# Performance work log

Measured on AMD Instinct MI355X. Metric: run time of the kernel, lower is better.

## Reference

```python
"""Hybrid autoregressive decoder trunk with four interleaved token mixers.

Layer i uses token mixer (i mod 4) alone and is followed by a dense squared-ReLU MLP:
  0: chunked spatial-gating MLP (gMLP style, causal 128x128 position mixing per channel group)
  1: short gated convolution (LFM2 style, B * conv3(C * h))
  2: multi-scale causal pooling (PoolFormer style, windows 2/4/8/16 per channel group)
  3: DSA sparse attention (lightning indexer -> top-k -> gathered MLA-style latent MQA attention)
Pre-RMSNorm before every sub-layer, plain residual adds, final RMSNorm. NoPE.

Inputs: x (BATCH, SEQ, D_MODEL) float32 plus per-layer weights (leading dim = number of
layers of that mixer type). Output: (BATCH, SEQ, D_MODEL).
"""
import jax, jax.numpy as jnp
from jax import lax

D_MODEL = 1024
BATCH = 16
SEQ = 4096
DEPTH = 4

N_MIXERS = 4
EPS = 1e-6
D_FF = 4 * D_MODEL

A_CHUNK = 128
A_GROUPS = 8
A_WIDTH = D_MODEL
A_GDIM = A_WIDTH // A_GROUPS

B_WIDTH = D_MODEL
B_KSIZE = 3

C_WINDOWS = (2, 4, 8, 16)
C_GROUPS = len(C_WINDOWS)
C_GDIM = D_MODEL // C_GROUPS

D_HEADS = 16
D_LAT = 128
D_VDIM = D_MODEL // D_HEADS
D_IDX_HEADS = 8
D_IDX_DIM = 64
D_TOPK_MAX = 256
D_QBLOCK = 128
D_SPLITS = (D_HEADS * D_LAT,
            D_HEADS * D_LAT + D_LAT,
            D_HEADS * D_LAT + D_LAT + D_IDX_HEADS * D_IDX_DIM,
            D_HEADS * D_LAT + D_LAT + D_IDX_HEADS * D_IDX_DIM + D_IDX_DIM)
D_IN_COLS = D_SPLITS[-1] + D_IDX_HEADS


def _type_counts():
    return [sum(1 for i in range(DEPTH) if i % N_MIXERS == m) for m in range(N_MIXERS)]


def rmsnorm(x, g):
    xf = x.astype(jnp.float32)
    y = xf * lax.rsqrt(jnp.mean(xf * xf, axis=-1, keepdims=True) + EPS)
    return (y * g.astype(jnp.float32)).astype(x.dtype)


def mixer_chunked_sgu(h, w_in, v_g, w_s, b_s, w_out):
    bsz, L, _ = h.shape
    z = jax.nn.gelu(h @ w_in)
    u, v = jnp.split(z, 2, axis=-1)
    v = rmsnorm(v, v_g)
    n = L // A_CHUNK
    v = v.reshape(bsz, n, A_CHUNK, A_GROUPS, A_GDIM)
    causal = jnp.tril(jnp.ones((A_CHUNK, A_CHUNK), dtype=bool))
    ws = jnp.where(causal[None], w_s, jnp.zeros_like(w_s)).astype(v.dtype)
    s = jnp.einsum('gts,bnsgc->bntgc', ws, v) + b_s.T.astype(v.dtype)[None, None, :, :, None]
    s = s.reshape(bsz, L, A_WIDTH)
    return (u * s) @ w_out


def mixer_short_conv(h, w_in, conv_w, w_out):
    bg, cg, hv = jnp.split(h @ w_in, 3, axis=-1)
    z = cg * hv
    y = lax.conv_general_dilated(z, conv_w.astype(z.dtype), window_strides=(1,),
                                 padding=[(B_KSIZE - 1, 0)],
                                 dimension_numbers=('NWC', 'WIO', 'NWC'),
                                 feature_group_count=B_WIDTH)
    return (bg * y) @ w_out


def mixer_multiscale_pool(h, w_in, w_grp, scale):
    bsz, L, _ = h.shape
    z = h @ w_in
    zf = z.astype(jnp.float32).reshape(bsz, L, C_GROUPS, C_GDIM)
    cs = jnp.cumsum(zf, axis=1)
    cs = jnp.concatenate([jnp.zeros_like(cs[:, :1]), cs], axis=1)
    t = jnp.arange(L)
    pooled = []
    for g, w in enumerate(C_WINDOWS):
        lo = jnp.maximum(t + 1 - w, 0)
        seg = cs[:, 1:, g] - cs[:, lo, g]
        cnt = (t + 1 - lo).astype(jnp.float32)
        pooled.append(seg / cnt[None, :, None])
    pooled = jnp.stack(pooled, axis=2) - zf
    y = jnp.einsum('blgc,gcd->blgd', pooled.astype(z.dtype), w_grp)
    return y.reshape(bsz, L, D_MODEL) * scale


def mixer_dsa(h, w_in, kv_g, w_uv, w_out):
    bsz, L, _ = h.shape
    topk = min(D_TOPK_MAX, L // 4)
    q, c, qi, ki, wi = jnp.split(h @ w_in, list(D_SPLITS), axis=-1)
    q = q.reshape(bsz, L, D_HEADS, D_LAT)
    c = rmsnorm(c, kv_g)
    qi = qi.reshape(bsz, L, D_IDX_HEADS, D_IDX_DIM)
    wi = wi * (D_IDX_HEADS ** -0.5 * D_IDX_DIM ** -0.5)
    n_blk = L // D_QBLOCK
    key_pos = jnp.arange(L)

    def to_blocks(a):
        return a.reshape(bsz, n_blk, D_QBLOCK, *a.shape[2:]).swapaxes(0, 1)

    def block(args):
        qb, qib, wib, blk = args
        qpos = blk * D_QBLOCK + jnp.arange(D_QBLOCK)
        logits = jnp.einsum('bthd,bsd->bths', qib, ki)
        score = jnp.einsum('bths,bth->bts', jax.nn.relu(logits).astype(jnp.float32),
                           wib.astype(jnp.float32))
        causal = key_pos[None, :] <= qpos[:, None]
        score = jnp.where(causal[None], score, -jnp.inf)
        _, idx = lax.top_k(score, topk)
        kv_sel = jax.vmap(lambda cb, ib: cb[ib])(c, idx)
        valid = idx <= qpos[None, :, None]
        att = jnp.einsum('bthd,btkd->bthk', qb, kv_sel).astype(jnp.float32) * (D_LAT ** -0.5)
        att = jnp.where(valid[:, :, None, :], att, -jnp.inf)
        p = jax.nn.softmax(att, axis=-1).astype(c.dtype)
        return jnp.einsum('bthk,btkd->bthd', p, kv_sel)

    o = lax.map(block, (to_blocks(q), to_blocks(qi), to_blocks(wi), jnp.arange(n_blk)))
    o = o.swapaxes(0, 1).reshape(bsz, L, D_HEADS, D_LAT)
    o = jnp.einsum('blhc,hcv->blhv', o, w_uv).reshape(bsz, L, D_HEADS * D_VDIM)
    return o @ w_out


def channel_mlp(h, w1, w2):
    a = jax.nn.relu(h @ w1)
    return (a * a) @ w2


def setup_inputs(seed: int = 0) -> dict:
    key = jax.random.key(seed)
    ks = iter(jax.random.split(key, 32))
    nA, nB, nC, nD = _type_counts()
    f32 = jnp.float32

    def nrm(shape, scale):
        return jax.random.normal(next(ks), shape, f32) * scale

    def gain(shape):
        return 1.0 + 0.02 * jax.random.normal(next(ks), shape, f32)

    return {
        "x": jax.random.normal(next(ks), (BATCH, SEQ, D_MODEL), f32),
        "norm_mix_g": gain((DEPTH, D_MODEL)),
        "norm_mlp_g": gain((DEPTH, D_MODEL)),
        "final_g": gain((D_MODEL,)),
        "a_w_in": nrm((nA, D_MODEL, 2 * A_WIDTH), D_MODEL ** -0.5),
        "a_v_g": gain((nA, A_WIDTH)),
        "a_w_s": nrm((nA, A_GROUPS, A_CHUNK, A_CHUNK), A_CHUNK ** -0.5),
        "a_b_s": gain((nA, A_GROUPS, A_CHUNK)),
        "a_w_out": nrm((nA, A_WIDTH, D_MODEL), A_WIDTH ** -0.5),
        "b_w_in": nrm((nB, D_MODEL, 3 * B_WIDTH), D_MODEL ** -0.5),
        "b_conv_w": nrm((nB, B_KSIZE, 1, B_WIDTH), B_KSIZE ** -0.5),
        "b_w_out": nrm((nB, B_WIDTH, D_MODEL), B_WIDTH ** -0.5),
        "c_w_in": nrm((nC, D_MODEL, D_MODEL), D_MODEL ** -0.5),
        "c_w_grp": nrm((nC, C_GROUPS, C_GDIM, C_GDIM), C_GDIM ** -0.5),
        "c_scale": gain((nC, D_MODEL)),
        "d_w_in": nrm((nD, D_MODEL, D_IN_COLS), D_MODEL ** -0.5),
        "d_kv_g": gain((nD, D_LAT)),
        "d_w_uv": nrm((nD, D_HEADS, D_LAT, D_VDIM), D_LAT ** -0.5),
        "d_w_out": nrm((nD, D_HEADS * D_VDIM, D_MODEL), (D_HEADS * D_VDIM) ** -0.5),
        "mlp_w1": nrm((DEPTH, D_MODEL, D_FF), D_MODEL ** -0.5),
        "mlp_w2": nrm((DEPTH, D_FF, D_MODEL), D_FF ** -0.5),
    }


def reference(x, norm_mix_g, norm_mlp_g, final_g, a_w_in, a_v_g, a_w_s, a_b_s, a_w_out,
              b_w_in, b_conv_w, b_w_out, c_w_in, c_w_grp, c_scale,
              d_w_in, d_kv_g, d_w_uv, d_w_out, mlp_w1, mlp_w2):
    for i in range(DEPTH):
        m, j = i % N_MIXERS, i // N_MIXERS
        h = rmsnorm(x, norm_mix_g[i])
        if m == 0:
            y = mixer_chunked_sgu(h, a_w_in[j], a_v_g[j], a_w_s[j], a_b_s[j], a_w_out[j])
        elif m == 1:
            y = mixer_short_conv(h, b_w_in[j], b_conv_w[j], b_w_out[j])
        elif m == 2:
            y = mixer_multiscale_pool(h, c_w_in[j], c_w_grp[j], c_scale[j])
        else:
            y = mixer_dsa(h, d_w_in[j], d_kv_g[j], d_w_uv[j], d_w_out[j])
        x = x + y
        x = x + channel_mlp(rmsnorm(x, norm_mlp_g[i]), mlp_w1[i], mlp_w2[i])
    return rmsnorm(x, final_g)
```

## Files before the change

### kernel.hip

```cpp
#include <hip/hip_runtime.h>
#include <hip/hip_cooperative_groups.h>
#include <cstdio>
namespace cg = cooperative_groups;

#ifndef PROBE_DUP
#define PROBE_DUP 0
#endif
#ifndef TOPK_HIST
#define TOPK_HIST 1
#endif
#ifndef PROBE_TOPK
#define PROBE_TOPK 0
#endif
#define LAS __attribute__((address_space(3)))
typedef unsigned short bf16_t;
typedef short bf16x8 __attribute__((ext_vector_type(8)));
typedef float f32x4 __attribute__((ext_vector_type(4)));
typedef float f32x2 __attribute__((ext_vector_type(2)));
typedef unsigned u32x4 __attribute__((ext_vector_type(4)));
typedef unsigned u32x2 __attribute__((ext_vector_type(2)));
typedef unsigned short u16x4 __attribute__((ext_vector_type(4)));

constexpr int MTOK = 65536, DM = 1024, SEQ = 4096;
constexpr size_t MiB = 1ull << 20;
constexpr size_t WS_XB = 0;
constexpr size_t WS_BIG = 128 * MiB;
constexpr size_t WS_CN = 640 * MiB;
constexpr size_t WS_IDX = 656 * MiB;
constexpr size_t WS_SS = 800 * MiB;
constexpr size_t WS_BAR = 688 * MiB;
constexpr size_t WS_W = 692 * MiB;
constexpr size_t W_A_IN = WS_W + 0 * MiB, W_A_OUT = WS_W + 4 * MiB, W_A_S = WS_W + 6 * MiB, W_B_IN = WS_W + 7 * MiB, W_B_OUT = WS_W + 13 * MiB,
                 W_C_IN = WS_W + 15 * MiB, W_C_GRP = WS_W + 17 * MiB, W_D_IN = WS_W + 18 * MiB, W_D_COMB = WS_W + 24 * MiB, W_1 = WS_W + 28 * MiB, W_2 = WS_W + 60 * MiB;
constexpr int DSA_LD = 2816;
constexpr int LDS_BYTES = 131072 + 1024 + 8192 + 4096;
constexpr int NPHASE = 47;

struct Params {
    const float *x, *norm_mix_g, *norm_mlp_g, *final_g, *a_w_in, *a_v_g, *a_w_s, *a_b_s, *a_w_out, *b_w_in, *b_conv_w, *b_w_out, *c_w_in, *c_w_grp, *c_scale,
        *d_w_in, *d_kv_g, *d_w_uv, *d_w_out, *mlp_w1, *mlp_w2;
    float* out; unsigned char* ws; int ph_lo, ph_hi;
};

__device__ __forceinline__ unsigned cvt_pk_bf16(float lo, float hi) { unsigned r; asm volatile("v_cvt_pk_bf16_f32 %0, %1, %2" : "=v"(r) : "v"(lo), "v"(hi)); return r; }
__device__ __forceinline__ int opaque_tid(int wv) { int l; asm volatile("v_mbcnt_lo_u32_b32 %0, -1, 0\n\tv_mbcnt_hi_u32_b32 %0, -1, %0" : "=v"(l)); return wv * 64 + l; }
__device__ __forceinline__ float bflo(unsigned w) { return __uint_as_float(w << 16); }
__device__ __forceinline__ float bfhi(unsigned w) { return __uint_as_float(w & 0xffff0000u); }
__device__ __forceinline__ float wave_sum(float v) {
#pragma unroll
    for (int o = 32; o; o >>= 1) v += __shfl_xor(v, o);
    return v;
}
__device__ __forceinline__ float sum16(const float* p) { const f32x4 a = *(const f32x4*)p, b = *(const f32x4*)(p + 4), c = *(const f32x4*)(p + 8), d = *(const f32x4*)(p + 12);
    return (((a[0] + a[1]) + (a[2] + a[3])) + ((b[0] + b[1]) + (b[2] + b[3]))) + (((c[0] + c[1]) + (c[2] + c[3])) + ((d[0] + d[1]) + (d[2] + d[3]))); }
__device__ __forceinline__ float xrow16_max(float x) {
    auto s = __builtin_amdgcn_permlane16_swap(__float_as_uint(x), __float_as_uint(x), false, false);
    x = fmaxf(__uint_as_float(s[0]), __uint_as_float(s[1]));
    auto t = __builtin_amdgcn_permlane32_swap(__float_as_uint(x), __float_as_uint(x), false, false);
    return fmaxf(__uint_as_float(t[0]), __uint_as_float(t[1]));
}
__device__ __forceinline__ float xrow16_sum(float x) {
    auto s = __builtin_amdgcn_permlane16_swap(__float_as_uint(x), __float_as_uint(x), false, false);
    x = __uint_as_float(s[0]) + __uint_as_float(s[1]);
    auto t = __builtin_amdgcn_permlane32_swap(__float_as_uint(x), __float_as_uint(x), false, false);
    return __uint_as_float(t[0]) + __uint_as_float(t[1]);
}
__device__ __forceinline__ unsigned off_b(unsigned row, unsigned ch) { return 256u * row + 16u * (ch ^ (((row & 3) << 2) | ((row >> 2) & 3))); }
__device__ __forceinline__ bf16x8 tr_read2(unsigned a0, unsigned a1) {
    u16x4 lo, hi;
    asm volatile("ds_read_b64_tr_b16 %0, %2\n\tds_read_b64_tr_b16 %1, %3\n\ts_waitcnt lgkmcnt(0)" : "=&v"(lo), "=&v"(hi) : "v"(a0), "v"(a1) : "memory");
    bf16x8 r; r[0] = (short)lo[0]; r[1] = (short)lo[1]; r[2] = (short)lo[2]; r[3] = (short)lo[3]; r[4] = (short)hi[0]; r[5] = (short)hi[1]; r[6] = (short)hi[2]; r[7] = (short)hi[3];
    return r;
}
__device__ __forceinline__ void tr_read8(const unsigned (&a)[8], bf16x8 (&r)[4]) {
    u16x4 v0, v1, v2, v3, v4, v5, v6, v7;
    asm volatile("ds_read_b64_tr_b16 %0, %8\n\tds_read_b64_tr_b16 %1, %9\n\tds_read_b64_tr_b16 %2, %10\n\tds_read_b64_tr_b16 %3, %11\n\t"
                 "ds_read_b64_tr_b16 %4, %12\n\tds_read_b64_tr_b16 %5, %13\n\tds_read_b64_tr_b16 %6, %14\n\tds_read_b64_tr_b16 %7, %15\n\ts_waitcnt lgkmcnt(0)"
                 : "=&v"(v0), "=&v"(v1), "=&v"(v2), "=&v"(v3), "=&v"(v4), "=&v"(v5), "=&v"(v6), "=&v"(v7)
                 : "v"(a[0]), "v"(a[1]), "v"(a[2]), "v"(a[3]), "v"(a[4]), "v"(a[5]), "v"(a[6]), "v"(a[7]) : "memory");
    const u16x4 lo[4] = {v0, v2, v4, v6}, hi[4] = {v1, v3, v5, v7};
#pragma unroll
    for (int i = 0; i < 4; ++i) { r[i][0] = (short)lo[i][0]; r[i][1] = (short)lo[i][1]; r[i][2] = (short)lo[i][2]; r[i][3] = (short)lo[i][3]; r[i][4] = (short)hi[i][0]; r[i][5] = (short)hi[i][1]; r[i][6] = (short)hi[i][2]; r[i][7] = (short)hi[i][3]; }
}

namespace pg8 {
constexpr int BM = 256, BK = 64, HALF = 128, HTB = HALF * BK * 2, STAGE_BYTES = 8 * HTB, NXCD = 8, WGM = 8;
__device__ __forceinline__ int lds_byte(int r, int c) { const int st = (r >> 4) * 2 + (c >> 5), rr = r & 15, cc = c & 31, ob = rr * 64 + cc * 2; return st * 1024 + (ob ^ (((ob >> 9) & 1) << 5)); }
__device__ __forceinline__ void stage_rc(int b, int& R, int& C) { const int st = b / 1024, sb = b % 1024, swz = sb ^ (((sb >> 9) & 1) << 5); R = (st >> 1) * 16 + swz / 64; C = (st & 1) * 32 + (swz % 64) / 2; }
__device__ __forceinline__ int perm32(int rho) { const int n = rho >> 4, i = rho & 15; return 8 * (i >> 2) + 4 * n + (i & 3); }
struct Unit { int pm, pn; };
struct Gemm { const bf16_t* A; const bf16_t* Bt; int M, N, K, lda, apn; };
struct StaticOrder {
    int nM, nN, nwg, G, c;
    __device__ void init(int M, int N, int G_, int c_) { nM = M / BM; nN = N / BM; nwg = nM * nN; G = G_; c = c_; }
    __device__ bool next(int i, Unit& u) const {
        const long L = (long)i * G + c; if (L >= nwg) return false;
        int wgid = (int)L; { const int q = nwg / NXCD, r = nwg % NXCD, xcd = wgid % NXCD, off = wgid / NXCD; wgid = (xcd < r ? xcd * (q + 1) : r * (q + 1) + (xcd - r) * q) + off; }
        const int nig = WGM * nN, gid = wgid / nig, fm = gid * WGM, gsz = (nM - fm) < WGM ? (nM - fm) : WGM;
        u.pm = fm + ((wgid % nig) % gsz); u.pn = (wgid % nig) / gsz; return true;
    }
};

__device__ __forceinline__ float gelu_tanh(float x) {
    const float y = 0.7978845608f * (x + 0.044715f * x * x * x);
    const float e = __builtin_amdgcn_exp2f(-2.885390082f * y);
    return x * __builtin_amdgcn_rcpf(1.0f + e);
}
struct EpiAct {
    static constexpr bool PERM = true;
    bf16_t* O; int ldc; const float* ss_in; float* ssv; int ACT;
    __device__ __forceinline__ void operator()(const f32x4 (&acc)[2][2][4][2], const Unit& u, int wr, int wc, int fr, int fq) const {
        const int row0 = u.pm * BM + wr * 64 + fr, col0 = u.pn * BM + wc * 32 + 8 * fq;
        float rsv[2][4];
#pragma unroll
        for (int ai = 0; ai < 2; ++ai)
#pragma unroll
            for (int m = 0; m < 4; ++m) {
                const f32x4 pz = *(const f32x4*)(ss_in + (size_t)(row0 + ai * HALF + m * 16) * 16 + 4 * fq);
                float s = (pz[0] + pz[1]) + (pz[2] + pz[3]); s = xrow16_sum(s);
                rsv[ai][m] = rsqrtf(s * (1.0f / 1024.0f) + 1e-6f);
            }
#pragma unroll
        for (int ai = 0; ai < 2; ++ai)
#pragma unroll
            for (int m = 0; m < 4; ++m) {
                const int row = row0 + ai * HALF + m * 16;
                const float rs = rsv[ai][m];
                bf16_t* rowp = O + (size_t)row * ldc + col0; float sq = 0.f;
#pragma unroll
                for (int bj = 0; bj < 2; ++bj) {
                    f32x4 v0 = acc[ai][bj][m][0] * rs, v1 = acc[ai][bj][m][1] * rs;
                    if (ACT == 1) {
#pragma unroll
                        for (int j = 0; j < 4; ++j) { v0[j] = gelu_tanh(v0[j]); v1[j] = gelu_tanh(v1[j]); sq += v0[j] * v0[j] + v1[j] * v1[j]; }
                    }
                    if (ACT == 2) {
#pragma unroll
                        for (int j = 0; j < 4; ++j) { const float a = fmaxf(v0[j], 0.f), b = fmaxf(v1[j], 0.f); v0[j] = a * a; v1[j] = b * b; }
                    }
                    u32x4 w; w.x = cvt_pk_bf16(v0[0], v0[1]); w.y = cvt_pk_bf16(v0[2], v0[3]); w.z = cvt_pk_bf16(v1[0], v1[1]); w.w = cvt_pk_bf16(v1[2], v1[3]);
                    *(u32x4*)(rowp + bj * HALF) = w;
                }
                if (ACT == 1) {
                    sq = xrow16_sum(sq);
                    if (u.pn >= 4 && fq == 0) ssv[(size_t)row * 16 + (u.pn - 4) * 4 + wc] = sq;
                }
            }
    }
};
struct EpiResid {
    static constexpr bool PERM = true;
    bf16_t* xb; float* ss_out;
    __device__ __forceinline__ void operator()(const f32x4 (&acc)[2][2][4][2], const Unit& u, int wr, int wc, int fr, int fq) const {
        const int row0 = u.pm * BM + wr * 64 + fr, col0 = u.pn * BM + wc * 32 + 8 * fq;
#pragma unroll
        for (int ai = 0; ai < 2; ++ai) {
            u32x4 xo[4][2];
#pragma unroll
            for (int m = 0; m < 4; ++m)
#pragma unroll
                for (int bj = 0; bj < 2; ++bj) xo[m][bj] = *(const u32x4*)(xb + (size_t)(row0 + ai * HALF + m * 16) * DM + col0 + bj * HALF);
#pragma unroll
            for (int m = 0; m < 4; ++m) {
                const int row = row0 + ai * HALF + m * 16; const size_t off = (size_t)row * DM + col0; float sq = 0.f;
#pragma unroll
                for (int bj = 0; bj < 2; ++bj) {
                    const u32x4 xw = xo[m][bj]; const f32x4 a0 = acc[ai][bj][m][0], a1 = acc[ai][bj][m][1];
                    const float v0 = bflo(xw.x) + a0[0], v1 = bfhi(xw.x) + a0[1], v2 = bflo(xw.y) + a0[2], v3 = bfhi(xw.y) + a0[3];
                    const float v4 = bflo(xw.z) + a1[0], v5 = bfhi(xw.z) + a1[1], v6 = bflo(xw.w) + a1[2], v7 = bfhi(xw.w) + a1[3];
                    u32x4 w; w.x = cvt_pk_bf16(v0, v1); w.y = cvt_pk_bf16(v2, v3); w.z = cvt_pk_bf16(v4, v5); w.w = cvt_pk_bf16(v6, v7);
                    *(u32x4*)(xb + off + bj * HALF) = w;
                    sq += ((v0 * v0 + v1 * v1) + (v2 * v2 + v3 * v3)) + ((v4 * v4 + v5 * v5) + (v6 * v6 + v7 * v7));
                }
                sq = xrow16_sum(sq);
                if (fq == 0) ss_out[(size_t)row * 16 + u.pn * 4 + wc] = sq;
            }
            asm volatile("" ::: "memory");
        }
    }
};

template <class Epi>
__device__ __forceinline__ void gemm_phase(LAS unsigned char* lds, const Gemm g, const StaticOrder& S, const Epi& E, int wv) {
    const int tid = opaque_tid(wv), wid = __builtin_amdgcn_readfirstlane(tid >> 6), lane = tid & 63, wr = wid >> 2, wc = wid & 3, fr = lane & 15, fq = lane >> 4;
    const int K = g.K, nt = K / BK, lda = g.lda;
    unsigned voffA[2], voffB[2];
#pragma unroll
    for (int i = 0; i < 2; ++i) { int R, C; stage_rc(tid * 16 + i * 8192, R, C); const int Rb = Epi::PERM ? ((R & ~31) + perm32(R & 31)) : R;
        voffA[i] = (unsigned)(R * lda + C) * 2u; voffB[i] = (unsigned)(Rb * K + C) * 2u; }
    const size_t kstep = (size_t)(BK * 2);
    const size_t hstepA = (size_t)HALF * lda * 2, hstepB = (size_t)HALF * K * 2;
    const size_t tstepA = 2 * hstepA, tstepB = 2 * hstepB;
    const unsigned ldsw = (unsigned)wid * 1024u;
    const int aoff = lds_byte(wr * 64 + fr, fq * 8), boff = lds_byte(wc * 32 + fr, fq * 8);
#define PG8_SA(b, h) (((b) * 2 + (h)) * HTB)
#define PG8_SB(b, h) ((4 + (b) * 2 + (h)) * HTB)
#define PG8_STAGE(bufoff, gbase, voff) do { _Pragma("unroll") for (int _i = 0; _i < 2; ++_i) \
        __builtin_amdgcn_global_load_lds((const unsigned*)((const char*)(gbase) + (voff)[_i]), (LAS unsigned*)(lds + (bufoff) + ldsw + _i * 8192), 16, 0, 0); } while (0)
#define PG8_LDA(dst, b, h) do { _Pragma("unroll") for (int m = 0; m < 4; ++m) _Pragma("unroll") for (int k = 0; k < 2; ++k) dst[m][k] = *(const LAS bf16x8*)(lds + PG8_SA(b, h) + aoff + m * 2048 + k * 1024); } while (0)
#define PG8_LDB(dst, b, h) do { _Pragma("unroll") for (int n = 0; n < 2; ++n) _Pragma("unroll") for (int k = 0; k < 2; ++k) dst[n][k] = *(const LAS bf16x8*)(lds + PG8_SB(b, h) + boff + n * 2048 + k * 1024); } while (0)
#define PG8_MMA(ai, bj, At, Bt) do { __builtin_amdgcn_s_setprio(1); _Pragma("unroll") for (int m = 0; m < 4; ++m) _Pragma("unroll") for (int n = 0; n < 2; ++n) _Pragma("unroll") for (int k = 0; k < 2; ++k) \
        acc[ai][bj][m][n] = __builtin_amdgcn_mfma_f32_16x16x32_bf16(Bt[n][k], At[m][k], acc[ai][bj][m][n], 0, 0, 0); __builtin_amdgcn_s_setprio(0); } while (0)
#define PG8_WAIT_V(n) asm volatile("s_waitcnt vmcnt(" #n ")" ::: "memory")
#define PG8_WAIT_L(n) asm volatile("s_waitcnt lgkmcnt(" #n ")" ::: "memory")
#define PG8_BAR __builtin_amdgcn_s_barrier()
#define PG8_SCHED __builtin_amdgcn_sched_barrier(0)
    Unit cur, nxt; int ui = 0;
    if (!S.next(0, cur)) return;
    f32x4 acc[2][2][4][2];
#pragma unroll
    for (int a = 0; a < 2; ++a)
#pragma unroll
        for (int b = 0; b < 2; ++b)
#pragma unroll
            for (int m = 0; m < 4; ++m)
#pragma unroll
                for (int n = 0; n < 2; ++n) acc[a][b][m][n] = (f32x4){0.f, 0.f, 0.f, 0.f};
    bf16x8 At[4][2], B0[2][2], B1[2][2];
    const char* cA = (const char*)g.A + (size_t)cur.pm * tstepA + (size_t)cur.pn * g.apn; const char* cB = (const char*)g.Bt + (size_t)cur.pn * tstepB;
    PG8_STAGE(PG8_SB(0, 0), cB, voffB); PG8_STAGE(PG8_SA(0, 0), cA, voffA); PG8_STAGE(PG8_SB(0, 1), cB + hstepB, voffB); PG8_STAGE(PG8_SA(0, 1), cA + hstepA, voffA);
    if (wr == 1) PG8_BAR;
    PG8_WAIT_V(4); PG8_BAR;
    PG8_STAGE(PG8_SB(1, 0), cB + kstep, voffB); PG8_STAGE(PG8_SA(1, 0), cA + kstep, voffA); PG8_STAGE(PG8_SB(1, 1), cB + hstepB + kstep, voffB);
    PG8_WAIT_V(6); PG8_BAR;
    for (;;) {
        const bool has_next = S.next(ui + 1, nxt);
        const char* nA = has_next ? (const char*)g.A + (size_t)nxt.pm * tstepA + (size_t)nxt.pn * g.apn : cA; const char* nB = has_next ? (const char*)g.Bt + (size_t)nxt.pn * tstepB : cB;
        for (int t = 0; t < nt; t += 2) {
            const bool last = (t == nt - 2);
            const char* a1 = cA + (size_t)(t + 1) * kstep;
            const char* a2 = last ? nA : cA + (size_t)(t + 2) * kstep; const char* b2 = last ? nB : cB + (size_t)(t + 2) * kstep;
            const char* a3 = a2 + kstep; const char* b3 = b2 + kstep;
            PG8_LDB(B0, 0, 0); PG8_SCHED; PG8_LDA(At, 0, 0); PG8_STAGE(PG8_SA(1, 1), a1 + hstepA, voffA);
            PG8_WAIT_L(8); PG8_BAR; PG8_WAIT_L(0); PG8_MMA(0, 0, At, B0); PG8_BAR; PG8_SCHED;
            PG8_LDB(B1, 0, 1); PG8_STAGE(PG8_SB(0, 0), b2, voffB);
            PG8_BAR; PG8_WAIT_L(0); PG8_MMA(0, 1, At, B1); PG8_BAR;
            PG8_LDA(At, 0, 1); PG8_STAGE(PG8_SA(0, 0), a2, voffA);
            PG8_BAR; PG8_WAIT_L(0); PG8_MMA(1, 0, At, B0); PG8_BAR; PG8_SCHED;
            PG8_STAGE(PG8_SB(0, 1), b2 + hstepB, voffB);
            PG8_WAIT_V(6); PG8_BAR; PG8_MMA(1, 1, At, B1); PG8_BAR;
            PG8_LDB(B0, 1, 0); PG8_SCHED; PG8_LDA(At, 1, 0); PG8_STAGE(PG8_SA(0, 1), a2 + hstepA, voffA);
            PG8_WAIT_L(8); PG8_BAR; PG8_WAIT_L(0); PG8_MMA(0, 0, At, B0); PG8_BAR; PG8_SCHED;
            PG8_LDB(B1, 1, 1); PG8_STAGE(PG8_SB(1, 0), b3, voffB);
            PG8_BAR; PG8_WAIT_L(0); PG8_MMA(0, 1, At, B1); PG8_BAR;
            PG8_LDA(At, 1, 1); PG8_STAGE(PG8_SA(1, 0), a3, voffA);
            PG8_BAR; PG8_WAIT_L(0); PG8_MMA(1, 0, At, B0); PG8_BAR; PG8_SCHED;
            PG8_STAGE(PG8_SB(1, 1), b3 + hstepB, voffB);
            PG8_WAIT_V(6); PG8_BAR; PG8_MMA(1, 1, At, B1); PG8_BAR;
        }
        E(acc, cur, wr, wc, fr, fq);
        if (!has_next) break;
#pragma unroll
        for (int a = 0; a < 2; ++a)
#pragma unroll
            for (int b = 0; b < 2; ++b)
#pragma unroll
                for (int m = 0; m < 4; ++m)
#pragma unroll
                    for (int n = 0; n < 2; ++n) acc[a][b][m][n] = (f32x4){0.f, 0.f, 0.f, 0.f};
        cur = nxt; cA = nA; cB = nB; ++ui;
    }
    PG8_WAIT_V(0);
    if (wr == 0) PG8_BAR;
    PG8_BAR;
#undef PG8_SA
#undef PG8_SB
#undef PG8_STAGE
#undef PG8_LDA
#undef PG8_LDB
#undef PG8_MMA
#undef PG8_WAIT_V
#undef PG8_WAIT_L
#undef PG8_BAR
#undef PG8_SCHED
}
}

__device__ void transpose_convert(int gw, int nw, int lane, const float* W, int K, int N, int Npad, bf16_t* Wt, int ldt, const float* rowgain, const float* colgain) {
    const int kb_n = K / 16, units = kb_n * (Npad / 256);
    for (int u = gw; u < units; u += nw) {
        const int k0 = (u % kb_n) * 16, n = (u / kb_n) * 256 + 4 * lane;
        f32x4 v[16];
        if (n < N) {
#pragma unroll
            for (int i = 0; i < 16; ++i) v[i] = *(const f32x4*)(W + (size_t)(k0 + i) * N + n);
            if (rowgain) {
#pragma unroll
                for (int i = 0; i < 16; ++i) v[i] *= rowgain[k0 + i];
            }
            if (colgain) { const f32x4 cgv = *(const f32x4*)(colgain + n);
#pragma unroll
                for (int i = 0; i < 16; ++i) v[i] *= cgv; }
        } else {
#pragma unroll
            for (int i = 0; i < 16; ++i) v[i] = (f32x4){0.f, 0.f, 0.f, 0.f};
        }
#pragma unroll
        for (int j = 0; j < 4; ++j) {
            u32x4 w0, w1; w0.x = cvt_pk_bf16(v[0][j], v[1][j]); w0.y = cvt_pk_bf16(v[2][j], v[3][j]); w0.z = cvt_pk_bf16(v[4][j], v[5][j]); w0.w = cvt_pk_bf16(v[6][j], v[7][j]);
            w1.x = cvt_pk_bf16(v[8][j], v[9][j]); w1.y = cvt_pk_bf16(v[10][j], v[11][j]); w1.z = cvt_pk_bf16(v[12][j], v[13][j]); w1.w = cvt_pk_bf16(v[14][j], v[15][j]);
            u32x4* dst = (u32x4*)(Wt + (size_t)(n + j) * ldt + k0); dst[0] = w0; dst[1] = w1;
        }
    }
}

__device__ void phase_prologue(const Params& p, LAS unsigned char* lds, int wv) {
    unsigned char* ws = p.ws;
    const int tid = opaque_tid(wv), lane = tid & 63, wave = tid >> 6;
    const int gw = blockIdx.x * 8 + wave, nw = gridDim.x * 8;
    const size_t gtid = (size_t)blockIdx.x * 512 + tid, gsz = (size_t)gridDim.x * 512;
    float* ss = (float*)(ws + WS_SS);
    bf16_t* xb = (bf16_t*)(ws + WS_XB);
    for (int row2 = (blockIdx.x * 8 + wave) * 2; row2 < MTOK; row2 += gridDim.x * 16) {
        f32x4 xv[2][4];
#pragma unroll
        for (int k = 0; k < 2; ++k)
#pragma unroll
            for (int i = 0; i < 4; ++i) xv[k][i] = ((const f32x4*)(p.x + (size_t)(row2 + k) * DM))[lane + 64 * i];
#pragma unroll
        for (int k = 0; k < 2; ++k) { const int row = row2 + k; float sq = 0.f;
#pragma unroll
            for (int i = 0; i < 4; ++i) { const f32x4 v = xv[k][i]; sq += (v[0] * v[0] + v[1] * v[1]) + (v[2] * v[2] + v[3] * v[3]);
                u32x2 w; w.x = cvt_pk_bf16(v[0], v[1]); w.y = cvt_pk_bf16(v[2], v[3]); *(u32x2*)(xb + (size_t)row * DM + (lane + 64 * i) * 4) = w; }
            sq = wave_sum(sq);
            if (lane < 16) ss[(size_t)row * 16 + lane] = lane == 0 ? sq : 0.f; }
    }
    transpose_convert(gw, nw, lane, p.a_w_in, 1024, 2048, 2048, (bf16_t*)(ws + W_A_IN), 1024, p.norm_mix_g + 0 * DM, nullptr);
    transpose_convert(gw, nw, lane, p.a_w_out, 1024, 1024, 1024, (bf16_t*)(ws + W_A_OUT), 1024, nullptr, nullptr);
    transpose_convert(gw, nw, lane, p.b_w_in, 1024, 3072, 3072, (bf16_t*)(ws + W_B_IN), 1024, p.norm_mix_g + 1 * DM, nullptr);
    transpose_convert(gw, nw, lane, p.b_w_out, 1024, 1024, 1024, (bf16_t*)(ws + W_B_OUT), 1024, nullptr, nullptr);
    transpose_convert(gw, nw, lane, p.c_w_in, 1024, 1024, 1024, (bf16_t*)(ws + W_C_IN), 1024, p.norm_mix_g + 2 * DM, nullptr);
    for (int g = 0; g < 4; ++g)
        transpose_convert(gw, nw, lane, p.c_w_grp + (size_t)g * 65536, 256, 256, 256, (bf16_t*)(ws + W_C_GRP) + (size_t)g * 65536, 256, nullptr, p.c_scale + g * 256);
// ... 144 lines not shown
            u32x4 fa[4], oa[4];
#pragma unroll
            for (int k = 0; k < 4; ++k) { const int r = r4 + k; fa[k] = *(const u32x4*)(z + (size_t)r * 1024 + ch);
                const int rr = ((r & (SEQ - 1)) - w >= 0) ? r - w : r; oa[k] = *(const u32x4*)(z + (size_t)rr * 1024 + ch); }
#pragma unroll
            for (int k = 0; k < 4; ++k) {
                const int r = r4 + k, tpos = r & (SEQ - 1);
                float f[8] = {bflo(fa[k].x), bfhi(fa[k].x), bflo(fa[k].y), bfhi(fa[k].y), bflo(fa[k].z), bfhi(fa[k].z), bflo(fa[k].w), bfhi(fa[k].w)};
#pragma unroll
                for (int j = 0; j < 8; ++j) S[j] += f[j];
                if (tpos - w >= 0) { float o[8] = {bflo(oa[k].x), bfhi(oa[k].x), bflo(oa[k].y), bfhi(oa[k].y), bflo(oa[k].z), bfhi(oa[k].z), bflo(oa[k].w), bfhi(oa[k].w)};
#pragma unroll
                    for (int j = 0; j < 8; ++j) S[j] -= o[j]; }
                const int cnt = (tpos + 1 < w) ? tpos + 1 : w; const float inv = 1.0f / (float)cnt;
                u32x4 o; o.x = cvt_pk_bf16(S[0] * inv - f[0], S[1] * inv - f[1]); o.y = cvt_pk_bf16(S[2] * inv - f[2], S[3] * inv - f[3]);
                o.z = cvt_pk_bf16(S[4] * inv - f[4], S[5] * inv - f[5]); o.w = cvt_pk_bf16(S[6] * inv - f[6], S[7] * inv - f[7]);
                *(u32x4*)(pooled + (size_t)r * 1024 + ch) = o;
            }
        }
    }
}

__device__ __forceinline__ int cnt_ge8(const unsigned* v, unsigned cand) {
    unsigned long long m0, m1, m2, m3, m4, m5, m6, m7;
    asm("v_cmp_le_u32_e64 %0, %8, %9\n\tv_cmp_le_u32_e64 %1, %8, %10\n\tv_cmp_le_u32_e64 %2, %8, %11\n\tv_cmp_le_u32_e64 %3, %8, %12\n\t"
        "v_cmp_le_u32_e64 %4, %8, %13\n\tv_cmp_le_u32_e64 %5, %8, %14\n\tv_cmp_le_u32_e64 %6, %8, %15\n\tv_cmp_le_u32_e64 %7, %8, %16"
        : "=&s"(m0), "=&s"(m1), "=&s"(m2), "=&s"(m3), "=&s"(m4), "=&s"(m5), "=&s"(m6), "=&s"(m7)
        : "s"(cand), "v"(v[0]), "v"(v[1]), "v"(v[2]), "v"(v[3]), "v"(v[4]), "v"(v[5]), "v"(v[6]), "v"(v[7]));
    return (__builtin_popcountll(m0) + __builtin_popcountll(m1)) + (__builtin_popcountll(m2) + __builtin_popcountll(m3)) +
           (__builtin_popcountll(m4) + __builtin_popcountll(m5)) + (__builtin_popcountll(m6) + __builtin_popcountll(m7));
}
__device__ __forceinline__ void hist_find(LAS unsigned* hist, int lane, int target, int& bin, int& above) {
    const u32x4 h = *(LAS u32x4*)(hist + 4 * lane);
    const int tot = (int)(h.x + h.y + h.z + h.w);
    int suf = tot;
    suf += __builtin_amdgcn_update_dpp(0, suf, 0x101, 0xf, 0xf, true);
    suf += __builtin_amdgcn_update_dpp(0, suf, 0x102, 0xf, 0xf, true);
    suf += __builtin_amdgcn_update_dpp(0, suf, 0x104, 0xf, 0xf, true);
    suf += __builtin_amdgcn_update_dpp(0, suf, 0x108, 0xf, 0xf, true);
    { const int r1 = __builtin_amdgcn_readlane(suf, 16), r2 = __builtin_amdgcn_readlane(suf, 32), r3 = __builtin_amdgcn_readlane(suf, 48); const int g = lane >> 4;
      suf += (g == 0) ? (r1 + r2 + r3) : (g == 1) ? (r2 + r3) : (g == 2) ? r3 : 0; }
    const int excl = suf - tot;
    const bool mine = (excl < target) && (suf >= target);
    int b, ab, c = excl;
    if (c + (int)h.w >= target) { b = 3; ab = c; } else { c += (int)h.w;
        if (c + (int)h.z >= target) { b = 2; ab = c; } else { c += (int)h.z;
            if (c + (int)h.y >= target) { b = 1; ab = c; } else { c += (int)h.y; b = 0; ab = c; } } }
    const unsigned long long m = __ballot(mine);
    const int src = m ? (int)__ffsll((long long)m) - 1 : 0;
    bin = __builtin_amdgcn_readlane(4 * lane + b, src); above = __builtin_amdgcn_readlane(ab, src);
}
__device__ void phase_topk(const Params& p, LAS unsigned char* lds, int wv) {
    unsigned char* ws = p.ws;
    const int tid = opaque_tid(wv), lane = tid & 63, wave = __builtin_amdgcn_readfirstlane(tid >> 6), g4 = lane >> 4, l15 = lane & 15;
    const bf16_t* din = (const bf16_t*)(ws + WS_BIG); bf16_t* cn = (bf16_t*)(ws + WS_CN); unsigned short* idx = (unsigned short*)(ws + WS_IDX);
    LAS unsigned short* S16 = (LAS unsigned short*)lds;
    constexpr int SROW = 4112;
    { const float kg0 = p.d_kv_g[2 * lane], kg1 = p.d_kv_g[2 * lane + 1];
      for (int row4 = (blockIdx.x * 8 + wave) * 4; row4 < MTOK; row4 += gridDim.x * 32) {
        unsigned raw[4];
#pragma unroll
        for (int j = 0; j < 4; ++j) raw[j] = *(const unsigned*)(din + (size_t)(row4 + j) * DSA_LD + 2048 + 2 * lane);
#pragma unroll
        for (int j = 0; j < 4; ++j) { const float a = bflo(raw[j]), b = bfhi(raw[j]);
            const float sq = wave_sum(a * a + b * b); const float rs = rsqrtf(sq * (1.0f / 128.0f) + 1e-6f);
            *(unsigned*)(cn + (size_t)(row4 + j) * 128 + 2 * lane) = cvt_pk_bf16(a * rs * kg0, b * rs * kg1); }
      } }
    for (int unit = blockIdx.x; unit < 4096; unit += gridDim.x) {
        const bool tiled = (4096 % (2 * (int)gridDim.x)) == 0;
        const int pi = tiled ? (unit / (2 * (int)gridDim.x)) * (int)gridDim.x + (unit % (int)gridDim.x) : (unit >> 1), hi = tiled ? (unit / (int)gridDim.x) & 1 : (unit & 1);
        const int b = pi >> 7, cc = pi & 127, qt = hi ? 255 - cc : cc, qpos0 = qt * 16; const size_t rowq0 = (size_t)b * SEQ + qpos0;
        bf16x8 Aq[8][2]; float wv[8][4];
#pragma unroll
        for (int pr = 0; pr < 8; ++pr) {
            const int qg = pr >> 1, hh = pr & 1;
            const bf16_t* base = din + (rowq0 + 4 * qg + (l15 >> 2)) * DSA_LD + 2176 + (4 * hh + (l15 & 3)) * 64;
            Aq[pr][0] = *(const bf16x8*)(base + 8 * g4); Aq[pr][1] = *(const bf16x8*)(base + 32 + 8 * g4);
            const u32x2 wr = *(const u32x2*)(din + (rowq0 + 4 * qg + g4) * DSA_LD + 2752 + 4 * hh);
            wv[pr][0] = bflo(wr.x) * 0.04419417382f; wv[pr][1] = bfhi(wr.x) * 0.04419417382f; wv[pr][2] = bflo(wr.y) * 0.04419417382f; wv[pr][3] = bfhi(wr.y) * 0.04419417382f;
        }
        const int nkt = (qpos0 + 15) / 16 + 1;
        {
        bf16x8 B0[4], B1[4], N0[4], N1[4];
#pragma unroll
        for (int j = 0; j < 4; ++j) { const int kt = (wave + 8 * j < nkt) ? wave + 8 * j : 0;
            const bf16_t* kb = din + ((size_t)b * SEQ + 16 * kt + l15) * DSA_LD + 2688;
            B0[j] = *(const bf16x8*)(kb + 8 * g4); B1[j] = *(const bf16x8*)(kb + 32 + 8 * g4); }
        for (int kt0 = wave; kt0 < nkt; kt0 += 32) {
#pragma unroll
            for (int j = 0; j < 4; ++j) { const int kt = (kt0 + 32 + 8 * j < nkt) ? kt0 + 32 + 8 * j : 0;
                const bf16_t* kb = din + ((size_t)b * SEQ + 16 * kt + l15) * DSA_LD + 2688;
                N0[j] = *(const bf16x8*)(kb + 8 * g4); N1[j] = *(const bf16x8*)(kb + 32 + 8 * g4); }
#pragma unroll
            for (int j = 0; j < 4; ++j) {
                const int kt = kt0 + 8 * j;
                if (kt < nkt) {
#pragma unroll
                    for (int qg = 0; qg < 4; ++qg) {
                        float part = 0.f;
#pragma unroll
                        for (int hh = 0; hh < 2; ++hh) {
                            const int pr = 2 * qg + hh;
                            f32x4 c = (f32x4){0.f, 0.f, 0.f, 0.f};
                            c = __builtin_amdgcn_mfma_f32_16x16x32_bf16(Aq[pr][0], B0[j], c, 0, 0, 0);
                            c = __builtin_amdgcn_mfma_f32_16x16x32_bf16(Aq[pr][1], B1[j], c, 0, 0, 0);
                            part += (fmaxf(c[0], 0.f) * wv[pr][0] + fmaxf(c[1], 0.f) * wv[pr][1]) + (fmaxf(c[2], 0.f) * wv[pr][2] + fmaxf(c[3], 0.f) * wv[pr][3]);
                        }
                        const _Float16 hsc = (_Float16)(part + 0.0f);
                        S16[(4 * qg + g4) * SROW + 16 * kt + l15] = __builtin_bit_cast(unsigned short, hsc);
                    }
                }
            }
#pragma unroll
            for (int j = 0; j < 4; ++j) { B0[j] = N0[j]; B1[j] = N1[j]; }
        }
        }
        __syncthreads();
        for (int qi2 = 0; qi2 < 2; ++qi2) {
            const int ql = wave + 8 * qi2;
            const int qpos = qpos0 + ql, n = qpos + 1; unsigned short* out = idx + (rowq0 + ql) * 256;
            int lk = lane; asm volatile("" : "+v"(lk));
            if (n <= 256) {
#pragma unroll
                for (int i = 0; i < 4; ++i) { const int j = lane + 64 * i; out[j] = (unsigned short)(j < n ? j : 0xFFFF); }
            } else {
                const int ni4 = (((n + 63) >> 6) + 3) & ~3;
                const LAS unsigned short* srow = S16 + ql * SROW;
                LAS unsigned* hist = (LAS unsigned*)(lds + 131600 + wave * 1024);
                LAS unsigned short* orow = (LAS unsigned short*)(lds + 139792 + wave * 512);
#define TOPK_KEY(i_) ({ const int key_ = lk + 64 * (i_); unsigned b_ = srow[key_]; b_ ^= (b_ & 0x8000u) ? 0xFFFFu : 0x8000u; (key_ < n) ? b_ : 0u; })
                int b1, above1, b2, above2;
                *(LAS u32x4*)(hist + 4 * lane) = (u32x4){0u, 0u, 0u, 0u};
                for (int i0 = 0; i0 < ni4; i0 += 4) {
#pragma unroll
                    for (int j = 0; j < 4; ++j) { const unsigned uk = TOPK_KEY(i0 + j); (void)__hip_atomic_fetch_add(hist + (uk >> 8), 1u, __ATOMIC_RELAXED, __HIP_MEMORY_SCOPE_WORKGROUP); }
                }
                hist_find(hist, lane, 256, b1, above1);
                *(LAS u32x4*)(hist + 4 * lane) = (u32x4){0u, 0u, 0u, 0u};
                for (int i0 = 0; i0 < ni4; i0 += 4) {
#pragma unroll
                    for (int j = 0; j < 4; ++j) { const unsigned uk = TOPK_KEY(i0 + j); if ((int)(uk >> 8) == b1) (void)__hip_atomic_fetch_add(hist + (uk & 255u), 1u, __ATOMIC_RELAXED, __HIP_MEMORY_SCOPE_WORKGROUP); }
                }
                hist_find(hist, lane, 256 - above1, b2, above2);
                const unsigned T = ((unsigned)b1 << 8) | (unsigned)b2;
                const int G = above1 + above2;
                const int need = 256 - G; int base = 0, tie_seen = 0;
                const unsigned long long ltmask = (1ull << lane) - 1ull;
                for (int i0 = 0; i0 < ni4; i0 += 4) {
#pragma unroll
                    for (int j = 0; j < 4; ++j) {
                        const unsigned uk = TOPK_KEY(i0 + j);
                        const bool gt = uk > T, eq = uk == T;
                        const unsigned long long meq = __ballot(eq);
                        const bool sel = gt || (eq && (tie_seen + __popcll(meq & ltmask)) < need);
                        const unsigned long long msel = __ballot(sel);
                        if (sel) orow[base + __popcll(msel & ltmask)] = (unsigned short)(lk + 64 * (i0 + j));
                        base += __popcll(msel); tie_seen += __popcll(meq);
                    }
                }
#undef TOPK_KEY
                *(u32x2*)(out + 4 * lane) = *(LAS u32x2*)(orow + 4 * lane);
            }
        }
        __syncthreads();
    }
}

__device__ void phase_attn(const Params& p, LAS unsigned char* lds, bool dry, int wv) {
    unsigned char* ws = p.ws;
    const int tid = opaque_tid(wv), lane = tid & 63, wave = __builtin_amdgcn_readfirstlane(tid >> 6), g4 = lane >> 4, l15 = lane & 15, q = l15 >> 2, pp = lane & 3;
    bf16_t* din = (bf16_t*)(ws + WS_BIG); const bf16_t* cn = (const bf16_t*)(ws + WS_CN); const unsigned short* idx = (const unsigned short*)(ws + WS_IDX);
    LAS unsigned char* wl = lds + wave * 8192; const unsigned wbase = (unsigned)(size_t)(unsigned char*)lds + wave * 8192;
    const float scale = 0.08838834764f;
    for (int Q = blockIdx.x * 8 + wave; Q < MTOK; Q += gridDim.x * 8) {
        const int b = Q >> 12, qpos = Q & (SEQ - 1); const int nvalid = qpos + 1 < 256 ? qpos + 1 : 256;
        bf16_t* qrow = din + (size_t)Q * DSA_LD;
        bf16x8 Bq[4];
#pragma unroll
        for (int s = 0; s < 4; ++s) Bq[s] = *(const bf16x8*)(qrow + l15 * 128 + 32 * s + 8 * g4);
        f32x4 O[8];
#pragma unroll
        for (int mt = 0; mt < 8; ++mt) O[mt] = (f32x4){0.f, 0.f, 0.f, 0.f};
        float mrun = -1e30f, lrun = 0.f;
        unsigned kid[16];
#pragma unroll
        for (int i = 0; i < 16; ++i) { const int slot = i * 16 + (lane >> 2); const unsigned v = idx[(size_t)Q * 256 + slot]; kid[i] = slot < nvalid ? v : 0u; }
        bf16x8 A[2][4], An[2][4];
#pragma unroll
// ... 98 lines not shown
__device__ __forceinline__ void xcd_barrier_complete(unsigned* bar, unsigned x, unsigned& nloc, unsigned& nx) {
    const unsigned G = gridDim.x * gridDim.y * gridDim.z;
    unsigned sum, cnt, mine, sp = 0u;
    for (;;) {
        sum = 0u; cnt = 0u; mine = 0u;
#pragma unroll
        for (unsigned j = 0; j < 16; ++j) { const unsigned c = xb_ld(&bar[XB_XCNT(j)]); sum += c; cnt += (c > 0u) ? 1u : 0u; mine = (j == x) ? c : mine; }
        if (sum == G) break;
        __builtin_amdgcn_s_sleep(1);
        if ((++sp & 255u) == 0u) { if (xb_ld(&bar[XB_TMO])) break; if (sp > XB_SPIN_CAP) { atomicAdd(&bar[XB_TMO], 1u); break; } }
    }
    nloc = mine > 0u ? mine : 1u; nx = cnt > 0u ? cnt : 1u;
}
__device__ __forceinline__ void xcd_barrier(const XcdBarrier& b, bool is_t0) {
    asm volatile("s_waitcnt vmcnt(0)" ::: "memory");
    __syncthreads();
    if (is_t0) {
        unsigned* bar = b.bar;
        __builtin_amdgcn_s_waitcnt(0);
        unsigned nloc = b.st[0], nx = b.st[1];
        if (nloc == 0u) { xcd_barrier_complete(bar, b.x, nloc, nx); b.st[0] = nloc; b.st[1] = nx; }
        const unsigned old = xb_add(&bar[XB_XSUB(b.x)], 1u);
        const unsigned gen = old / nloc;
        if (old + 1u == (gen + 1u) * nloc) {
            __builtin_amdgcn_fence(__ATOMIC_RELEASE, "agent");
            asm volatile("s_waitcnt vmcnt(0)" ::: "memory");
            const unsigned og = xb_add(&bar[XB_TOP], 1u);
            const unsigned tg = og / nx;
            if (og + 1u == (tg + 1u) * nx) xb_add(&bar[XB_TOPGEN], 1u);
            else XB_SPIN(xb_ld(&bar[XB_TOPGEN]) == tg, bar);
            __builtin_amdgcn_fence(__ATOMIC_ACQUIRE, "agent");
            xb_add(&bar[XB_XGEN(b.x)], 1u);
            asm volatile("s_waitcnt vmcnt(0)" ::: "memory");
        } else {
            XB_SPIN(xb_ld(&bar[XB_XGEN(b.x)]) == gen, bar);
            __builtin_amdgcn_fence(__ATOMIC_ACQUIRE, "agent");
            asm volatile("s_waitcnt vmcnt(0)" ::: "memory");
        }
    }
    __syncthreads();
}

enum { K_PRO = 0, K_GACT, K_GRES, K_SGU, K_CONV, K_POOL, K_TOPK, K_ATTN, K_FINAL };
struct PhaseDesc { int kind, act, lda, apn, N, K, ldc, ss_idx, m0, M; size_t a_off, w_off; };
__device__ __forceinline__ PhaseDesc mk_act(int act, size_t w_off, int N, int ss_idx) { PhaseDesc d{}; d.kind = K_GACT; d.act = act; d.lda = 1024; d.apn = 0; d.N = N; d.K = 1024; d.ldc = N; d.ss_idx = ss_idx; d.m0 = 0; d.M = MTOK; d.a_off = WS_XB; d.w_off = w_off; return d; }
__device__ __forceinline__ PhaseDesc mk_res(size_t a_off, int lda, int apn, size_t w_off, int K, int ss_idx) { PhaseDesc d{}; d.kind = K_GRES; d.lda = lda; d.apn = apn; d.N = 1024; d.K = K; d.ss_idx = ss_idx; d.m0 = 0; d.M = MTOK; d.a_off = a_off; d.w_off = w_off; return d; }
__device__ __forceinline__ PhaseDesc mk_kind(int kind) { PhaseDesc d{}; d.kind = kind; return d; }
constexpr int MLP_Q = 4, MQ = MTOK / MLP_Q;
__device__ __forceinline__ PhaseDesc mk_mlp(int l, int j) {
    const int q = j >> 1;
    if ((j & 1) == 0) { PhaseDesc d = mk_act(2, W_1 + (size_t)l * 8 * MiB, 4096, 2 * l + 1); d.m0 = q * MQ; d.M = MQ; d.a_off = WS_XB + (size_t)q * MQ * 1024 * 2; return d; }
    PhaseDesc d = mk_res(WS_BIG, 4096, 0, W_2 + (size_t)l * 8 * MiB, 4096, 2 * l + 2); d.m0 = q * MQ; d.M = MQ; return d;
}
__device__ __forceinline__ PhaseDesc phase_desc(int ph) {
    if (ph >= 4 && ph < 12) return mk_mlp(0, ph - 4);
    if (ph >= 15 && ph < 23) return mk_mlp(1, ph - 15);
    if (ph >= 26 && ph < 34) return mk_mlp(2, ph - 26);
    if (ph >= 38 && ph < 46) return mk_mlp(3, ph - 38);
    switch (ph) {
    case 0: return mk_kind(K_PRO);
    case 1: return mk_act(1, W_A_IN, 2048, 0);
    case 2: return mk_kind(K_SGU);
    case 3: return mk_res(WS_BIG + 256 * MiB, 1024, 0, W_A_OUT, 1024, 1);
    case 12: return mk_act(0, W_B_IN, 3072, 2);
    case 13: return mk_kind(K_CONV);
    case 14: return mk_res(WS_BIG + 384 * MiB, 1024, 0, W_B_OUT, 1024, 3);
    case 23: return mk_act(0, W_C_IN, 1024, 4);
    case 24: return mk_kind(K_POOL);
    case 25: return mk_res(WS_BIG + 128 * MiB, 1024, 512, W_C_GRP, 256, 5);
    case 34: return mk_act(0, W_D_IN, DSA_LD, 6);
    case 35: return mk_kind(K_TOPK);
    case 36: return mk_kind(K_ATTN);
    case 37: return mk_res(WS_BIG, DSA_LD, 0, W_D_COMB, 2048, 7);
    default: return mk_kind(K_FINAL);
    }
}

__device__ __forceinline__ void run_phase(int ph, const Params& p, LAS unsigned char* lds, bool dry, int wv) {
    const PhaseDesc d = phase_desc(ph);
    unsigned char* ws = p.ws; float* ss = (float*)(ws + WS_SS);
    if (d.kind == K_GACT || d.kind == K_GRES) {
        pg8::Gemm g; g.A = (const bf16_t*)(ws + d.a_off); g.Bt = (const bf16_t*)(ws + d.w_off); g.M = d.M; g.N = d.N; g.K = d.K; g.lda = d.lda; g.apn = d.apn;
        pg8::StaticOrder S; S.init(d.M, d.N, gridDim.x, blockIdx.x);
        if (d.kind == K_GACT) { pg8::EpiAct E; E.O = (bf16_t*)(ws + WS_BIG); E.ldc = d.ldc; E.ss_in = ss + ((size_t)d.ss_idx * MTOK + d.m0) * 16; E.ssv = ss + (size_t)9 * MTOK * 16; E.ACT = d.act; pg8::gemm_phase(lds, g, S, E, wv); }
        else { pg8::EpiResid E; E.xb = (bf16_t*)(ws + WS_XB) + (size_t)d.m0 * DM; E.ss_out = ss + ((size_t)d.ss_idx * MTOK + d.m0) * 16; pg8::gemm_phase(lds, g, S, E, wv); }
    }
    else if (d.kind == K_PRO) phase_prologue(p, lds, wv);
    else if (d.kind == K_SGU) phase_sgu(p, lds, wv);
    else if (d.kind == K_CONV) phase_conv(p, wv);
    else if (d.kind == K_POOL) phase_pool(p, wv);
    else if (d.kind == K_TOPK) phase_topk(p, lds, wv);
    else if (d.kind == K_ATTN) phase_attn(p, lds, dry, wv);
    else phase_final(p, wv);
}

__global__ void __launch_bounds__(512, 2) fwd_megakernel(Params p) {
    extern __shared__ __attribute__((aligned(16))) unsigned char lds_raw[];
    LAS unsigned char* lds = (LAS unsigned char*)lds_raw;
    const int wv = __builtin_amdgcn_readfirstlane((int)threadIdx.x >> 6);
    volatile LAS unsigned* bst = (volatile LAS unsigned*)(lds + 131584);
    XcdBarrier xbar; xbar.bar = (unsigned*)(p.ws + WS_BAR); xbar.x = 0; xbar.st = bst;
    if (p.ph_hi - p.ph_lo > 1) {
        if (threadIdx.x == 0) { bst[0] = 0u; bst[1] = 0u; }
        if (blockIdx.x == 0) { unsigned* bw = (unsigned*)(p.ws + WS_BAR); for (int i = threadIdx.x; i < XCD_BAR_WORDS; i += 512) bw[i] = 0u; }
        __syncthreads();
    }
    for (int ph = p.ph_lo; ph < p.ph_hi; ++ph) {
#if PROBE_DUP
        const int reps = ((PROBE_DUP >> ph) & 1) ? 2 : 1;
        for (int r = 0; r < reps; ++r) { run_phase(ph, p, lds, r + 1 < reps, wv); if (r + 1 < reps) cg::this_grid().sync(); }
#else
        run_phase(ph, p, lds, false, wv);
#endif
        if (ph + 1 < p.ph_hi) {
            if (ph == p.ph_lo) { cg::this_grid().sync(); xbar = xcd_barrier_post((unsigned*)(p.ws + WS_BAR), bst, opaque_tid(wv) == 0); }
            else xcd_barrier(xbar, opaque_tid(wv) == 0);
        }
    }
}

#ifndef MK_MULTI
#define MK_MULTI 0
#endif

extern "C" void kernel_launch(void* const* d_in, const int* in_sizes, int n_in, void* d_out, int out_size, void* d_ws, size_t ws_size, hipStream_t stream) {
    static int grid = 0;
    if (grid == 0) {
        int dev = 0, cus = 0, per_cu = 0;
        hipGetDevice(&dev);
        hipDeviceGetAttribute(&cus, hipDeviceAttributeMultiprocessorCount, dev);
        if (hipFuncSetAttribute((const void*)fwd_megakernel, hipFuncAttributeMaxDynamicSharedMemorySize, LDS_BYTES) != hipSuccess) { fprintf(stderr, "hipFuncSetAttribute failed\n"); grid = -1; return; }
        if (hipOccupancyMaxActiveBlocksPerMultiprocessor(&per_cu, (const void*)fwd_megakernel, 512, LDS_BYTES) != hipSuccess || per_cu < 1) { fprintf(stderr, "occupancy query: %d\n", per_cu); per_cu = 1; }
        (void)hipGetLastError();
        grid = cus * (per_cu > 1 ? 1 : per_cu);
        if (ws_size < 840 * MiB) { fprintf(stderr, "workspace too small\n"); grid = -1; return; }
    }
    if (grid < 0) return;
    Params p{};
    const float** pp = (const float**)&p;
    for (int i = 0; i < 21; ++i) pp[i] = (const float*)d_in[i];
    p.out = (float*)d_out; p.ws = (unsigned char*)d_ws;
#if MK_MULTI
    for (int ph = 0; ph < NPHASE; ++ph) {
        p.ph_lo = ph; p.ph_hi = ph + 1;
        hipLaunchKernelGGL(fwd_megakernel, dim3(grid), dim3(512), LDS_BYTES, stream, p);
    }
#else
    p.ph_lo = 0; p.ph_hi = NPHASE;
    void* args[] = {&p};
    hipError_t e = hipLaunchCooperativeKernel((const void*)fwd_megakernel, dim3(grid), dim3(512), args, LDS_BYTES, stream);
    if (e != hipSuccess) fprintf(stderr, "cooperative launch failed: %s (grid %d)\n", hipGetErrorString(e), grid);
#endif
}
```

Baseline: 8.379 ms.

## Precompute per-row RMS scales in LDS and stage indexer keys through LDS

Before each activation GEMM phase, every block computes the rsqrt row-norm scale for all rows it will process and stores them in an LDS table. The epilogue then reads this table instead of reloading and shuffle-reducing the 16 partial sums per row. Separately, the top-k indexer now loads key tiles with row-contiguous coalesced global reads and transposes them through a per-wave LDS staging area into the MFMA operand layout. LDS use grows by 18 KB per block, which may limit occupancy, and the extra LDS round trips and barrier add latency.

```diff
diff --git a/kernel.hip b/kernel.hip
--- a/kernel.hip
+++ b/kernel.hip
@@ -33,7 +33,8 @@
 constexpr size_t W_A_IN = WS_W + 0 * MiB, W_A_OUT = WS_W + 4 * MiB, W_A_S = WS_W + 6 * MiB, W_B_IN = WS_W + 7 * MiB, W_B_OUT = WS_W + 13 * MiB,
                  W_C_IN = WS_W + 15 * MiB, W_C_GRP = WS_W + 17 * MiB, W_D_IN = WS_W + 18 * MiB, W_D_COMB = WS_W + 24 * MiB, W_1 = WS_W + 28 * MiB, W_2 = WS_W + 60 * MiB;
 constexpr int DSA_LD = 2816;
-constexpr int LDS_BYTES = 131072 + 1024 + 8192 + 4096;
+constexpr int LDS_BYTES = 131072 + 1024 + 8192 + 4096 + 18432;
+constexpr int LDS_STG = 143888;
 constexpr int NPHASE = 47;
 
 struct Params {
@@ -108,17 +109,15 @@
 }
 struct EpiAct {
     static constexpr bool PERM = true;
-    bf16_t* O; int ldc; const float* ss_in; float* ssv; int ACT;
-    __device__ __forceinline__ void operator()(const f32x4 (&acc)[2][2][4][2], const Unit& u, int wr, int wc, int fr, int fq) const {
+    bf16_t* O; int ldc; const float* ss_in; float* ssv; int ACT; const LAS float* rstab;
+    __device__ __forceinline__ void operator()(const f32x4 (&acc)[2][2][4][2], const Unit& u, int ui, int wr, int wc, int fr, int fq) const {
         const int row0 = u.pm * BM + wr * 64 + fr, col0 = u.pn * BM + wc * 32 + 8 * fq;
         float rsv[2][4];
 #pragma unroll
         for (int ai = 0; ai < 2; ++ai)
 #pragma unroll
             for (int m = 0; m < 4; ++m) {
-                const f32x4 pz = *(const f32x4*)(ss_in + (size_t)(row0 + ai * HALF + m * 16) * 16 + 4 * fq);
-                float s = (pz[0] + pz[1]) + (pz[2] + pz[3]); s = xrow16_sum(s);
-                rsv[ai][m] = rsqrtf(s * (1.0f / 1024.0f) + 1e-6f);
+                rsv[ai][m] = rstab[ui * 256 + ai * HALF + wr * 64 + m * 16 + fr];
             }
 #pragma unroll
         for (int ai = 0; ai < 2; ++ai)
@@ -151,7 +150,7 @@
 struct EpiResid {
     static constexpr bool PERM = true;
     bf16_t* xb; float* ss_out;
-    __device__ __forceinline__ void operator()(const f32x4 (&acc)[2][2][4][2], const Unit& u, int wr, int wc, int fr, int fq) const {
+    __device__ __forceinline__ void operator()(const f32x4 (&acc)[2][2][4][2], const Unit& u, int ui, int wr, int wc, int fr, int fq) const {
         const int row0 = u.pm * BM + wr * 64 + fr, col0 = u.pn * BM + wc * 32 + 8 * fq;
 #pragma unroll
         for (int ai = 0; ai < 2; ++ai) {
@@ -180,6 +179,13 @@
     }
 };
 
+__device__ __forceinline__ void act_rs_table(LAS float* tab, const StaticOrder& S, const float* ss_in, int tid) {
+    Unit u;
+    for (int i = 0; S.next(i, u); ++i) {
+        if (tid < 256) tab[i * 256 + tid] = rsqrtf(sum16(ss_in + (size_t)(u.pm * BM + tid) * 16) * (1.0f / 1024.0f) + 1e-6f);
+    }
+    __syncthreads();
+}
 template <class Epi>
 __device__ __forceinline__ void gemm_phase(LAS unsigned char* lds, const Gemm g, const StaticOrder& S, const Epi& E, int wv) {
     const int tid = opaque_tid(wv), wid = __builtin_amdgcn_readfirstlane(tid >> 6), lane = tid & 63, wr = wid >> 2, wc = wid & 3, fr = lane & 15, fq = lane >> 4;
@@ -248,7 +254,7 @@
             PG8_STAGE(PG8_SB(1, 1), b3 + hstepB, voffB);
             PG8_WAIT_V(6); PG8_BAR; PG8_MMA(1, 1, At, B1); PG8_BAR;
         }
-        E(acc, cur, wr, wc, fr, fq);
+        E(acc, cur, ui, wr, wc, fr, fq);
         if (!has_next) break;
 #pragma unroll
         for (int a = 0; a < 2; ++a)
@@ -559,19 +565,22 @@
         const int nkt = (qpos0 + 15) / 16 + 1;
         {
         bf16x8 B0[4], B1[4], N0[4], N1[4];
+        LAS unsigned char* kst = lds + LDS_STG + wave * 2304;
 #pragma unroll
         for (int j = 0; j < 4; ++j) { const int kt = (wave + 8 * j < nkt) ? wave + 8 * j : 0;
-            const bf16_t* kb = din + ((size_t)b * SEQ + 16 * kt + l15) * DSA_LD + 2688;
-            B0[j] = *(const bf16x8*)(kb + 8 * g4); B1[j] = *(const bf16x8*)(kb + 32 + 8 * g4); }
+            const bf16_t* kb = din + ((size_t)b * SEQ + 16 * kt + (lane >> 3)) * DSA_LD + 2688 + 8 * (lane & 7);
+            B0[j] = *(const bf16x8*)(kb); B1[j] = *(const bf16x8*)(kb + (size_t)8 * DSA_LD); }
         for (int kt0 = wave; kt0 < nkt; kt0 += 32) {
 #pragma unroll
             for (int j = 0; j < 4; ++j) { const int kt = (kt0 + 32 + 8 * j < nkt) ? kt0 + 32 + 8 * j : 0;
-                const bf16_t* kb = din + ((size_t)b * SEQ + 16 * kt + l15) * DSA_LD + 2688;
-                N0[j] = *(const bf16x8*)(kb + 8 * g4); N1[j] = *(const bf16x8*)(kb + 32 + 8 * g4); }
+                const bf16_t* kb = din + ((size_t)b * SEQ + 16 * kt + (lane >> 3)) * DSA_LD + 2688 + 8 * (lane & 7);
+                N0[j] = *(const bf16x8*)(kb); N1[j] = *(const bf16x8*)(kb + (size_t)8 * DSA_LD); }
 #pragma unroll
             for (int j = 0; j < 4; ++j) {
                 const int kt = kt0 + 8 * j;
                 if (kt < nkt) {
+                    *(LAS bf16x8*)(kst + (lane >> 3) * 144 + (lane & 7) * 16) = B0[j]; *(LAS bf16x8*)(kst + (8 + (lane >> 3)) * 144 + (lane & 7) * 16) = B1[j];
+                    const bf16x8 F0 = *(const LAS bf16x8*)(kst + l15 * 144 + g4 * 16), F1 = *(const LAS bf16x8*)(kst + l15 * 144 + 64 + g4 * 16);
 #pragma unroll
                     for (int qg = 0; qg < 4; ++qg) {
                         float part = 0.f;
@@ -579,8 +588,8 @@
                         for (int hh = 0; hh < 2; ++hh) {
                             const int pr = 2 * qg + hh;
                             f32x4 c = (f32x4){0.f, 0.f, 0.f, 0.f};
-                            c = __builtin_amdgcn_mfma_f32_16x16x32_bf16(Aq[pr][0], B0[j], c, 0, 0, 0);
-                            c = __builtin_amdgcn_mfma_f32_16x16x32_bf16(Aq[pr][1], B1[j], c, 0, 0, 0);
+                            c = __builtin_amdgcn_mfma_f32_16x16x32_bf16(Aq[pr][0], F0, c, 0, 0, 0);
+                            c = __builtin_amdgcn_mfma_f32_16x16x32_bf16(Aq[pr][1], F1, c, 0, 0, 0);
                             part += (fmaxf(c[0], 0.f) * wv[pr][0] + fmaxf(c[1], 0.f) * wv[pr][1]) + (fmaxf(c[2], 0.f) * wv[pr][2] + fmaxf(c[3], 0.f) * wv[pr][3]);
                         }
                         const _Float16 hsc = (_Float16)(part + 0.0f);
@@ -845,7 +854,8 @@
     if (d.kind == K_GACT || d.kind == K_GRES) {
         pg8::Gemm g; g.A = (const bf16_t*)(ws + d.a_off); g.Bt = (const bf16_t*)(ws + d.w_off); g.M = d.M; g.N = d.N; g.K = d.K; g.lda = d.lda; g.apn = d.apn;
         pg8::StaticOrder S; S.init(d.M, d.N, gridDim.x, blockIdx.x);
-        if (d.kind == K_GACT) { pg8::EpiAct E; E.O = (bf16_t*)(ws + WS_BIG); E.ldc = d.ldc; E.ss_in = ss + ((size_t)d.ss_idx * MTOK + d.m0) * 16; E.ssv = ss + (size_t)9 * MTOK * 16; E.ACT = d.act; pg8::gemm_phase(lds, g, S, E, wv); }
+        if (d.kind == K_GACT) { pg8::EpiAct E; E.O = (bf16_t*)(ws + WS_BIG); E.ldc = d.ldc; E.ss_in = ss + ((size_t)d.ss_idx * MTOK + d.m0) * 16; E.ssv = ss + (size_t)9 * MTOK * 16; E.ACT = d.act; E.rstab = (const LAS float*)(lds + LDS_STG);
+            pg8::act_rs_table((LAS float*)(lds + LDS_STG), S, E.ss_in, opaque_tid(wv)); pg8::gemm_phase(lds, g, S, E, wv); }
         else { pg8::EpiResid E; E.xb = (bf16_t*)(ws + WS_XB) + (size_t)d.m0 * DM; E.ss_out = ss + ((size_t)d.ss_idx * MTOK + d.m0) * 16; pg8::gemm_phase(lds, g, S, E, wv); }
     }
     else if (d.kind == K_PRO) phase_prologue(p, lds, wv);
```

Result: faster. 8.047 ms (-4.0%).
